# Optimization experiments

Hardware: AMD Instinct MI355X
Metric: run time of the kernel (lower is better)

## Reference

```python
import math
import jax, jax.numpy as jnp
from jax import lax
import numpy as np

D_MODEL = 1024
BATCH = 8
SEQ = 2048
DEPTH = 1
DEC_BATCH = 128
DEC_SEQ = 8

D_MIX = 2 * D_MODEL
D_M = D_MIX // 2
D_H = D_MIX - D_M
M_HEADS = 4
M_DV = D_M // M_HEADS
M_DK = M_DV // 2
CONV_W = 4
H_HEADS = 8
H_DK = D_H // H_HEADS
H_DV = D_H // H_HEADS
CHUNK = 64
EPS = 1e-6
SPLITS = (D_M, D_M, D_M, D_H, D_H, D_H, D_H)
N_IN = sum(SPLITS)
GATE_IN = 2 * M_HEADS * M_DK + D_M


def rmsnorm(x, g):
    xf = x.astype(jnp.float32)
    y = xf * lax.rsqrt(jnp.mean(xf * xf, -1, keepdims=True) + EPS)
    return y * g.astype(jnp.float32)


def layernorm(x, g):
    xf = x.astype(jnp.float32)
    mu = jnp.mean(xf, -1, keepdims=True)
    var = jnp.mean(jnp.square(xf - mu), -1, keepdims=True)
    return (xf - mu) * lax.rsqrt(var + EPS) * g.astype(jnp.float32)


def causal_conv(x, buf, w, b):
    T = x.shape[1]
    xp = jnp.concatenate([buf.astype(x.dtype), x], axis=1)
    y = sum(xp[:, j:j + T] * w[j] for j in range(CONV_W)) + b
    return y, xp[:, -(CONV_W - 1):]


def to_chunks(a, nC, L):
    return jnp.moveaxis(a.reshape(a.shape[:2] + (nC, L) + a.shape[3:]), 2, 0)


def from_chunks(a):
    a = jnp.moveaxis(a, 0, 2)
    return a.reshape(a.shape[:2] + (a.shape[2] * a.shape[3],) + a.shape[4:])


def mlstm_scan(q, k, v, ig, lf, C0, n0, m0):
    T = q.shape[2]
    L = math.gcd(T, CHUNK)
    nC = T // L
    causal = jnp.tril(jnp.ones((L, L), bool))

    def step(carry, inp):
        C, n, m = carry
        qc, kc, vc, ic, fc = inp
        b = jnp.cumsum(fc, -1)
        logD = jnp.where(causal, b[..., :, None] - b[..., None, :] + ic[..., None, :], -jnp.inf)
        m_inter = b + m[..., None]
        m_t = jnp.maximum(jnp.max(logD, -1), m_inter)
        D = jnp.exp(logD - m_t[..., None])
        g = jnp.exp(m_inter - m_t)
        s = jnp.einsum('bhtk,bhsk->bhts', qc, kc) * D
        num = jnp.einsum('bhts,bhsv->bhtv', s, vc) + g[..., None] * jnp.einsum('bhtk,bhkv->bhtv', qc, C)
        den = jnp.sum(s, -1) + g * jnp.einsum('bhtk,bhk->bht', qc, n)
        h = num / jnp.maximum(jnp.abs(den), jnp.exp(-m_t))[..., None]
        w = D[..., -1, :]
        decay = g[..., -1]
        C_new = decay[..., None, None] * C + jnp.einsum('bhs,bhsk,bhsv->bhkv', w, kc, vc)
        n_new = decay[..., None] * n + jnp.einsum('bhs,bhsk->bhk', w, kc)
        return (C_new, n_new, m_t[..., -1]), h

    xs = (to_chunks(q, nC, L), to_chunks(k, nC, L), to_chunks(v, nC, L),
          to_chunks(ig, nC, L), to_chunks(lf, nC, L))
    (C, n, m), h = lax.scan(step, (C0, n0, m0), xs)
    return from_chunks(h), C, n, m


def hgrn2_scan(q, k, v, lf, S0):
    T = q.shape[2]
    L = math.gcd(T, CHUNK)
    nC = T // L
    causal = jnp.tril(jnp.ones((L, L), bool))[:, :, None]

    def step(S, inp):
        qc, kc, vc, fc = inp
        b = jnp.cumsum(fc, 2)
        diff = b[:, :, :, None, :] - b[:, :, None, :, :]
        D = jnp.exp(jnp.where(causal, diff, -jnp.inf))
        A = jnp.einsum('bhtk,bhsk,bhtsk->bhts', qc, kc, D)
        o = jnp.einsum('bhts,bhsv->bhtv', A, vc) + jnp.einsum('bhtk,bhkv->bhtv', qc * jnp.exp(b), S)
        kd = kc * jnp.exp(b[:, :, -1:] - b)
        S_new = jnp.exp(b[:, :, -1])[..., None] * S + jnp.einsum('bhsk,bhsv->bhkv', kd, vc)
        return S_new, o

    xs = (to_chunks(q, nC, L), to_chunks(k, nC, L), to_chunks(v, nC, L), to_chunks(lf, nC, L))
    S, o = lax.scan(step, S0, xs)
    return from_chunks(o), S


def mixer_layer(x, conv_buf, C0, n0, m0, S0, lb, g_norm, w_in, conv_w, conv_b, w_q, w_k, w_v,
                w_gate, b_gate, m_ln, m_skip, h_norm, w_out):
    B, T, _ = x.shape
    dt = x.dtype
    f32 = jnp.float32
    xn = rmsnorm(x, g_norm).astype(dt)
    proj = xn @ w_in
    offs = np.cumsum((0,) + SPLITS)
    xm, zm, om, fh, qh, ih, zh = [proj[..., offs[i]:offs[i + 1]] for i in range(len(SPLITS))]

    xc, conv_new = causal_conv(xm, conv_buf, conv_w, conv_b)
    xc = jax.nn.silu(xc)
    xc_h = xc.reshape(B, T, M_HEADS, M_DV)
    xm_h = xm.reshape(B, T, M_HEADS, M_DV)
    q = jnp.einsum('bthd,hdk->bthk', xc_h, w_q)
    k = jnp.einsum('bthd,hdk->bthk', xc_h, w_k)
    v = jnp.einsum('bthd,hdv->bthv', xm_h, w_v)
    gate_in = jnp.concatenate([q.reshape(B, T, -1), k.reshape(B, T, -1), v.reshape(B, T, -1)], -1)
    gates = (gate_in @ w_gate + b_gate).astype(f32)
    ig = jnp.transpose(gates[..., :M_HEADS], (0, 2, 1))
    lf = jnp.transpose(jax.nn.log_sigmoid(gates[..., M_HEADS:]), (0, 2, 1))
    qf = jnp.transpose(q, (0, 2, 1, 3)).astype(f32) * (M_DK ** -0.5)
    kf = jnp.transpose(k, (0, 2, 1, 3)).astype(f32)
    vf = jnp.transpose(v, (0, 2, 1, 3)).astype(f32)
    hm, C1, n1, m1 = mlstm_scan(qf, kf, vf, ig, lf, C0.astype(f32), n0.astype(f32), m0.astype(f32))
    hm = layernorm(jnp.transpose(hm, (0, 2, 1, 3)), m_ln).reshape(B, T, D_M)
    hm = hm * jax.nn.sigmoid(om.astype(f32))
    hm = (hm + m_skip * xc.astype(f32)) * jax.nn.silu(zm.astype(f32))

    fl = fh.astype(f32)
    lbf = lb.astype(f32)
    logf = jnp.log(lbf + (1.0 - lbf) * jax.nn.sigmoid(fl))
    kh = (1.0 - lbf) * jax.nn.sigmoid(-fl)
    qs = jax.nn.silu(qh.astype(f32))
    heads = lambda a: jnp.transpose(a.reshape(B, T, H_HEADS, -1), (0, 2, 1, 3))
    oh, S1 = hgrn2_scan(heads(qs), heads(kh), heads(ih.astype(f32)), heads(logf), S0.astype(f32))
    oh = rmsnorm(jnp.transpose(oh, (0, 2, 1, 3)), h_norm).reshape(B, T, D_H)
    oh = oh * jax.nn.silu(zh.astype(f32))

    mix = jnp.concatenate([hm, oh], -1).astype(dt)
    y = x + mix @ w_out
    return y, conv_new, C1, n1, m1, S1


def setup_inputs(seed: int = 0) -> dict:
    key = jax.random.key(seed)
    ks = jax.random.split(key, 24)
    nrm = jax.random.normal
    f32 = jnp.float32
    b_gate = jnp.concatenate([0.1 * nrm(ks[0], (DEPTH, M_HEADS), f32),
                              3.0 + 0.1 * nrm(ks[1], (DEPTH, M_HEADS), f32)], -1)
    return {
        "x_prompt": nrm(ks[2], (BATCH, SEQ, D_MODEL), f32),
        "x_sample": nrm(ks[3], (DEC_BATCH, DEC_SEQ, D_MODEL), f32),
        "state_mlstm_conv": nrm(ks[4], (DEPTH, DEC_BATCH, CONV_W - 1, D_M), f32),
        "state_mlstm_C": nrm(ks[5], (DEPTH, DEC_BATCH, M_HEADS, M_DK, M_DV), f32),
        "state_mlstm_n": nrm(ks[6], (DEPTH, DEC_BATCH, M_HEADS, M_DK), f32),
        "state_mlstm_m": nrm(ks[7], (DEPTH, DEC_BATCH, M_HEADS), f32),
        "state_hgrn_S": nrm(ks[8], (DEPTH, DEC_BATCH, H_HEADS, H_DK, H_DV), f32),
        "g_norm": 1.0 + 0.02 * nrm(ks[9], (DEPTH, D_MODEL), f32),
        "w_in": nrm(ks[10], (DEPTH, D_MODEL, N_IN), f32) * D_MODEL ** -0.5,
        "conv_w": nrm(ks[11], (DEPTH, CONV_W, D_M), f32) * CONV_W ** -0.5,
        "conv_b": 0.02 * nrm(ks[12], (DEPTH, D_M), f32),
        "w_q": nrm(ks[13], (DEPTH, M_HEADS, M_DV, M_DK), f32) * M_DV ** -0.5,
        "w_k": nrm(ks[14], (DEPTH, M_HEADS, M_DV, M_DK), f32) * M_DV ** -0.5,
        "w_v": nrm(ks[15], (DEPTH, M_HEADS, M_DV, M_DV), f32) * M_DV ** -0.5,
        "w_gate": nrm(ks[16], (DEPTH, GATE_IN, 2 * M_HEADS), f32) * GATE_IN ** -0.5,
        "b_gate": b_gate,
        "m_ln": 1.0 + 0.02 * nrm(ks[17], (DEPTH, M_HEADS, M_DV), f32),
        "m_skip": 1.0 + 0.02 * nrm(ks[18], (DEPTH, D_M), f32),
        "lb_param": 0.5 * nrm(ks[19], (DEPTH + 1, D_H), f32),
        "h_norm": 1.0 + 0.02 * nrm(ks[20], (DEPTH, H_HEADS, H_DV), f32),
        "w_out": nrm(ks[21], (DEPTH, D_MIX, D_MODEL), f32) * D_MIX ** -0.5,
        "g_final": 1.0 + 0.02 * nrm(ks[22], (D_MODEL,), f32),
    }


def reference(x_prompt, x_sample, state_mlstm_conv, state_mlstm_C, state_mlstm_n, state_mlstm_m,
              state_hgrn_S, g_norm, w_in, conv_w, conv_b, w_q, w_k, w_v, w_gate, b_gate, m_ln,
              m_skip, lb_param, h_norm, w_out, g_final):
    f32 = jnp.float32
    lb_all = jnp.cumsum(jax.nn.softmax(lb_param.astype(f32), axis=0), axis=0)
    Bp = x_prompt.shape[0]
    zC = jnp.zeros((Bp, M_HEADS, M_DK, M_DV), f32)
    zn = jnp.zeros((Bp, M_HEADS, M_DK), f32)
    zm = jnp.zeros((Bp, M_HEADS), f32)
    zS = jnp.zeros((Bp, H_HEADS, H_DK, H_DV), f32)
    zconv = jnp.zeros((Bp, CONV_W - 1, D_M), x_prompt.dtype)
    hp, hs = x_prompt, x_sample
    p_new = [[] for _ in range(5)]
    s_new = [[] for _ in range(5)]
    for l in range(DEPTH):
        w = (lb_all[l], g_norm[l], w_in[l], conv_w[l], conv_b[l], w_q[l], w_k[l], w_v[l],
             w_gate[l], b_gate[l], m_ln[l], m_skip[l], h_norm[l], w_out[l])
        hp, *pst = mixer_layer(hp, zconv, zC, zn, zm, zS, *w)
        hs, *sst = mixer_layer(hs, state_mlstm_conv[l], state_mlstm_C[l], state_mlstm_n[l],
                               state_mlstm_m[l], state_hgrn_S[l], *w)
        for i in range(5):
            p_new[i].append(pst[i])
            s_new[i].append(sst[i])
    y_prompt = rmsnorm(hp, g_final).astype(x_prompt.dtype)
    y_sample = rmsnorm(hs, g_final).astype(x_sample.dtype)
    p_conv, p_C, p_n, p_m, p_S = [jnp.stack(a, 0) for a in p_new]
    s_conv, s_C, s_n, s_m, s_S = [jnp.stack(a, 0) for a in s_new]
    return (y_prompt, y_sample, p_conv, p_C, p_n, p_m, p_S, s_conv, s_C, s_n, s_m, s_S)
```

## Files before the change

kernel.hip:

```cpp
#include <hip/hip_runtime.h>
#include <hip/hip_cooperative_groups.h>
#include <cstdio>
namespace cg = cooperative_groups;

typedef unsigned short bf16_t;
typedef short bf16x8 __attribute__((ext_vector_type(8)));
typedef float f32x4 __attribute__((ext_vector_type(4)));
typedef float f32x16 __attribute__((ext_vector_type(16)));
typedef unsigned u32x4 __attribute__((ext_vector_type(4)));
typedef unsigned u32x2 __attribute__((ext_vector_type(2)));
#define LAS __attribute__((address_space(3)))

constexpr int NROWS_P = 16384, NROWS = 17408, DM = 1024;
constexpr size_t UB = (size_t)NROWS * 1024 * 2;
constexpr size_t WS_U0 = 0;
constexpr size_t WS_WOUT = 7 * UB;
constexpr size_t WS_WQK = WS_WOUT + 4194304;
constexpr size_t WS_WV = WS_WQK + 524288;
constexpr size_t WS_GATES = WS_WV + 524288;
constexpr size_t WS_DEN = WS_GATES + (size_t)NROWS * 32;
constexpr size_t WS_MT = WS_DEN + (size_t)NROWS * 16;
constexpr size_t WS_END = WS_MT + (size_t)NROWS * 16;
constexpr size_t YS_XN = 0, YS_WIN = UB, YS_XC = 0, YS_Q = UB, YS_K = UB + UB / 2;
constexpr size_t O_Y = 0, O_PCONV = 17825792, O_PC = 17850368, O_PN = 18898944, O_PM = 18903040, O_PS = 18903072,
                 O_SCONV = 19951648, O_SC = 20344864, O_SN = 37122080, O_SM = 37187616, O_SS = 37188128;

constexpr int LDS_BYTES = 158224;

struct Params {
    const float* x_prompt; const float* x_sample; const float* st_conv; const float* st_C; const float* st_n; const float* st_m; const float* st_S;
    const float* g_norm; const float* w_in; const float* conv_w; const float* conv_b; const float* w_q; const float* w_k; const float* w_v;
    const float* w_gate; const float* b_gate; const float* m_ln; const float* m_skip; const float* lb_param; const float* h_norm; const float* w_out; const float* g_final;
    float* out; unsigned char* ws;
};

typedef __bf16 bf16v2 __attribute__((ext_vector_type(2)));
typedef float f32x2 __attribute__((ext_vector_type(2)));
__device__ __forceinline__ unsigned cvt_pk_bf16(float lo, float hi) { const f32x2 v = {lo, hi}; const bf16v2 r = __builtin_convertvector(v, bf16v2); return __builtin_bit_cast(unsigned, r); }
__device__ __forceinline__ bf16_t f2bf(float f) { return (bf16_t)(cvt_pk_bf16(f, 0.f) & 0xffffu); }
__device__ __forceinline__ float bf2f(bf16_t v) { return __uint_as_float(((unsigned)v) << 16); }
__device__ __forceinline__ float bflo(unsigned w) { return __uint_as_float(w << 16); }
__device__ __forceinline__ float bfhi(unsigned w) { return __uint_as_float(w & 0xffff0000u); }
__device__ __forceinline__ int fresh_tid() { int t = threadIdx.x; asm volatile("" : "+v"(t)); return t; }
__device__ __forceinline__ float sigmoidf_(float x) { return __frcp_rn(1.0f + __expf(-x)); }
__device__ __forceinline__ void unpack8(const u32x4 v, float* f) { f[0] = bflo(v.x); f[1] = bfhi(v.x); f[2] = bflo(v.y); f[3] = bfhi(v.y); f[4] = bflo(v.z); f[5] = bfhi(v.z); f[6] = bflo(v.w); f[7] = bfhi(v.w); }
__device__ __forceinline__ u32x4 pack8(const float* f) { u32x4 w; w.x = cvt_pk_bf16(f[0], f[1]); w.y = cvt_pk_bf16(f[2], f[3]); w.z = cvt_pk_bf16(f[4], f[5]); w.w = cvt_pk_bf16(f[6], f[7]); return w; }

namespace pg8 {
constexpr int BM = 256, BK = 64, HALF = 128, HTB = HALF * BK * 2, STAGE_BYTES = 8 * HTB, NXCD = 8, WGM = 8;
__host__ __device__ __forceinline__ int lds_byte(int r, int c) { const int st = (r >> 4) * 2 + (c >> 5), rr = r & 15, cc = c & 31, ob = rr * 64 + cc * 2; return st * 1024 + (ob ^ (((ob >> 9) & 1) << 5)); }
__host__ __device__ __forceinline__ void stage_rc(int b, int& R, int& C) { const int st = b / 1024, sb = b % 1024, swz = sb ^ (((sb >> 9) & 1) << 5); R = (st >> 1) * 16 + swz / 64; C = (st & 1) * 32 + (swz % 64) / 2; }
__host__ __device__ __forceinline__ int perm32(int rho) { const int n = rho >> 4, i = rho & 15; return 8 * (i >> 2) + 4 * n + (i & 3); }

struct Unit { int pm, pn; const char* a; const char* b; };

template <class Epi, class Sched>
__device__ __forceinline__ void gemm_phase(LAS unsigned char* lds, const int K, const int lda, const Sched& S, const Epi& E) {
    const int tid = fresh_tid(), wid = __builtin_amdgcn_readfirstlane(tid >> 6), lane = tid & 63, wr = wid >> 2, wc = wid & 3, fr = lane & 15, fq = lane >> 4;
    const int nt = K / BK;
    unsigned voffA[2], voffB[2];
#pragma unroll
    for (int i = 0; i < 2; ++i) { int R, C; stage_rc(tid * 16 + i * 8192, R, C); const int Rb = Epi::PERM ? ((R & ~31) + perm32(R & 31)) : R;
        voffA[i] = (unsigned)(R * lda + C) * 2u; voffB[i] = (unsigned)(Rb * K + C) * 2u; }
    const size_t kstep = (size_t)(BK * 2);
    const size_t hstepA = (size_t)HALF * lda * 2, hstepB = (size_t)HALF * K * 2;
    const unsigned ldsw = (unsigned)wid * 1024u;
    const int aoff = lds_byte(wr * 64 + fr, fq * 8), boff = lds_byte(wc * 32 + fr, fq * 8);
#define PG8_SA(b, h) (((b) * 2 + (h)) * HTB)
#define PG8_SB(b, h) ((4 + (b) * 2 + (h)) * HTB)
#define PG8_STAGE(bufoff, gbase, voff) do { _Pragma("unroll") for (int _i = 0; _i < 2; ++_i) \
        __builtin_amdgcn_global_load_lds((const unsigned*)((const char*)(gbase) + (voff)[_i]), (LAS unsigned*)(lds + (bufoff) + ldsw + _i * 8192), 16, 0, 0); } while (0)
#define PG8_LDA(dst, b, h) do { _Pragma("unroll") for (int m = 0; m < 4; ++m) _Pragma("unroll") for (int k = 0; k < 2; ++k) dst[m][k] = *(const LAS bf16x8*)(lds + PG8_SA(b, h) + aoff + m * 2048 + k * 1024); } while (0)
#define PG8_LDB(dst, b, h) do { _Pragma("unroll") for (int n = 0; n < 2; ++n) _Pragma("unroll") for (int k = 0; k < 2; ++k) dst[n][k] = *(const LAS bf16x8*)(lds + PG8_SB(b, h) + boff + n * 2048 + k * 1024); } while (0)
#define PG8_MMA(ai, bj, At, Bt) do { __builtin_amdgcn_s_setprio(1); _Pragma("unroll") for (int m = 0; m < 4; ++m) _Pragma("unroll") for (int n = 0; n < 2; ++n) _Pragma("unroll") for (int k = 0; k < 2; ++k) \
        acc[ai][bj][m][n] = __builtin_amdgcn_mfma_f32_16x16x32_bf16(Bt[n][k], At[m][k], acc[ai][bj][m][n], 0, 0, 0); __builtin_amdgcn_s_setprio(0); } while (0)
#define PG8_WAIT_V(n) asm volatile("s_waitcnt vmcnt(" #n ")" ::: "memory")
#define PG8_WAIT_L(n) asm volatile("s_waitcnt lgkmcnt(" #n ")" ::: "memory")
#define PG8_BAR __builtin_amdgcn_s_barrier()
#define PG8_SCHED __builtin_amdgcn_sched_barrier(0)
    Unit cur, nxt; int ui = 0;
    if (!S.next(0, cur)) return;
    f32x4 acc[2][2][4][2];
#pragma unroll
    for (int a = 0; a < 2; ++a)
#pragma unroll
        for (int b = 0; b < 2; ++b)
#pragma unroll
            for (int m = 0; m < 4; ++m)
#pragma unroll
                for (int n = 0; n < 2; ++n) acc[a][b][m][n] = (f32x4){0.f, 0.f, 0.f, 0.f};
    bf16x8 At[4][2], B0[2][2], B1[2][2];
    const char* cA = cur.a; const char* cB = cur.b;
    PG8_STAGE(PG8_SB(0, 0), cB, voffB); PG8_STAGE(PG8_SB(0, 1), cB + hstepB, voffB); PG8_STAGE(PG8_SA(0, 0), cA, voffA); PG8_STAGE(PG8_SA(0, 1), cA + hstepA, voffA);
    if (wr == 1) PG8_BAR;
    PG8_WAIT_V(2); PG8_BAR;
    PG8_STAGE(PG8_SB(1, 0), cB + kstep, voffB); PG8_STAGE(PG8_SA(1, 0), cA + kstep, voffA); PG8_STAGE(PG8_SB(1, 1), cB + hstepB + kstep, voffB);
    PG8_WAIT_V(6); PG8_BAR;
    for (;;) {
        const bool has_next = S.next(ui + 1, nxt);
        const char* nA = has_next ? nxt.a : cA; const char* nB = has_next ? nxt.b : cB;
        for (int t = 0; t < nt; t += 2) {
            const bool last = (t == nt - 2);
            const char* a1 = cA + (size_t)(t + 1) * kstep;
            const char* a2 = last ? nA : cA + (size_t)(t + 2) * kstep; const char* b2 = last ? nB : cB + (size_t)(t + 2) * kstep;
            const char* a3 = a2 + kstep; const char* b3 = b2 + kstep;
            PG8_LDB(B0, 0, 0); PG8_LDB(B1, 0, 1); PG8_SCHED; PG8_LDA(At, 0, 0); PG8_STAGE(PG8_SA(1, 1), a1 + hstepA, voffA);
            PG8_WAIT_V(8); PG8_WAIT_L(0); PG8_BAR; PG8_MMA(0, 0, At, B0); PG8_MMA(0, 1, At, B1); PG8_BAR; PG8_SCHED;
            PG8_LDA(At, 0, 1); PG8_STAGE(PG8_SB(0, 0), b2, voffB); PG8_STAGE(PG8_SB(0, 1), b2 + hstepB, voffB); PG8_STAGE(PG8_SA(0, 0), a2, voffA);
            PG8_WAIT_V(8); PG8_WAIT_L(0); PG8_BAR; PG8_MMA(1, 0, At, B0); PG8_MMA(1, 1, At, B1); PG8_BAR; PG8_SCHED;
            PG8_LDB(B0, 1, 0); PG8_LDB(B1, 1, 1); PG8_SCHED; PG8_LDA(At, 1, 0); PG8_STAGE(PG8_SA(0, 1), a2 + hstepA, voffA);
            PG8_WAIT_V(8); PG8_WAIT_L(0); PG8_BAR; PG8_MMA(0, 0, At, B0); PG8_MMA(0, 1, At, B1); PG8_BAR; PG8_SCHED;
            PG8_LDA(At, 1, 1); PG8_STAGE(PG8_SB(1, 0), b3, voffB); PG8_STAGE(PG8_SB(1, 1), b3 + hstepB, voffB); PG8_STAGE(PG8_SA(1, 0), a3, voffA);
            PG8_WAIT_V(8); PG8_WAIT_L(0); PG8_BAR; PG8_MMA(1, 0, At, B0); PG8_MMA(1, 1, At, B1); PG8_BAR; PG8_SCHED;
        }
        E(acc, cur, wr, wc, fr, fq);
        if (!has_next) break;
#pragma unroll
        for (int a = 0; a < 2; ++a)
// ... 38 lines not shown
        u.a = A + ((size_t)u.pm * 256 * 1024 + u.pn * 256) * 2; u.b = W + (size_t)u.pn * 256 * 256 * 2; return true;
    }
};

struct EpiProj {
    static constexpr bool PERM = true;
    unsigned char* ws; const float* lbp;
    __device__ __forceinline__ void operator()(const f32x4 (&acc)[2][2][4][2], const Unit& u, int wr, int wc, int fr, int fq) const {
        const int ub = u.pn >> 2;
        bf16_t* base = (bf16_t*)(ws + (size_t)ub * UB);
        const int row0 = u.pm * BM + wr * 64 + fr, col0 = (u.pn & 3) * 256 + wc * 32 + 8 * fq;
        const int mode = (u.pm < 64) ? (ub == 3 ? 1 : (ub == 4 ? 2 : 0)) : 0;
        float lb[2][8];
        if (mode == 1) {
#pragma unroll
            for (int bj = 0; bj < 2; ++bj)
#pragma unroll
                for (int e = 0; e < 8; ++e) { const int c = col0 + bj * HALF + e; lb[bj][e] = __frcp_rn(1.0f + __expf(lbp[1024 + c] - lbp[c])); }
        }
#pragma unroll
        for (int ai = 0; ai < 2; ++ai)
#pragma unroll
            for (int m = 0; m < 4; ++m) { bf16_t* rowp = base + (size_t)(row0 + ai * HALF + m * 16) * 1024 + col0;
#pragma unroll
                for (int bj = 0; bj < 2; ++bj) { float v[8];
#pragma unroll
                    for (int e = 0; e < 4; ++e) { v[e] = acc[ai][bj][m][0][e]; v[4 + e] = acc[ai][bj][m][1][e]; }
                    if (mode == 1) {
#pragma unroll
                        for (int e = 0; e < 8; ++e) v[e] = __logf(lb[bj][e] + (1.0f - lb[bj][e]) * sigmoidf_(v[e]));
                    } else if (mode == 2) {
#pragma unroll
                        for (int e = 0; e < 8; ++e) v[e] = v[e] * sigmoidf_(v[e]);
                    }
                    *(u32x4*)(rowp + bj * HALF) = pack8(v); } }
    }
};
template <int TYPE> struct EpiQkv {
    static constexpr bool PERM = true;
    bf16_t* o;
    __device__ __forceinline__ void operator()(const f32x4 (&acc)[2][2][4][2], const Unit& u, int wr, int wc, int fr, int fq) const {
        constexpr int ld = TYPE ? 1024 : 512; constexpr size_t bjoff = TYPE ? 128 : (UB / 4);
        bf16_t* base = o + u.pn * (TYPE ? 256 : 128) + (size_t)(u.pm * BM + wr * 64 + fr) * ld + wc * 32 + 8 * fq;
#pragma unroll
        for (int ai = 0; ai < 2; ++ai)
#pragma unroll
            for (int m = 0; m < 4; ++m) { bf16_t* rowp = base + (size_t)(ai * HALF + m * 16) * ld;
#pragma unroll
                for (int bj = 0; bj < 2; ++bj) { const f32x4 v0 = acc[ai][bj][m][0], v1 = acc[ai][bj][m][1];
                    u32x4 w; w.x = cvt_pk_bf16(v0[0], v0[1]); w.y = cvt_pk_bf16(v0[2], v0[3]); w.z = cvt_pk_bf16(v1[0], v1[1]); w.w = cvt_pk_bf16(v1[2], v1[3]);
                    *(u32x4*)(rowp + bj * bjoff) = w; } }
    }
};
struct EpiOut {
    static constexpr bool PERM = false;
    float* y; const float* xp; const float* xs;
    __device__ __forceinline__ void operator()(const f32x4 (&acc)[2][2][4][2], const Unit& u, int wr, int wc, int fr, int fq) const {
        const int row0 = u.pm * BM + wr * 64 + fr, col0 = u.pn * BM + wc * 32 + 4 * fq;
        const float* xb = (u.pm < 64) ? xp : (xs - (size_t)NROWS_P * 1024);
#pragma unroll
        for (int ai = 0; ai < 2; ++ai)
#pragma unroll
            for (int m = 0; m < 4; ++m) { const size_t ro = (size_t)(row0 + ai * HALF + m * 16) * 1024 + col0;
#pragma unroll
                for (int bj = 0; bj < 2; ++bj)
#pragma unroll
                    for (int n = 0; n < 2; ++n) { const f32x4 xv = *(const f32x4*)(xb + ro + bj * HALF + n * 16); *(f32x4*)(y + ro + bj * HALF + n * 16) = acc[ai][bj][m][n] + xv; } }
    }
};
}

__device__ __forceinline__ float wave_sum(float v) {
#pragma unroll
    for (int o = 32; o >= 1; o >>= 1) v += __shfl_xor(v, o);
    return v;
}

__device__ __forceinline__ void tr_tile(LAS float* tile, const float* __restrict__ src, int ld_src, bf16_t* __restrict__ dst, int ld_dst, int r0, int c0) {
    const int tid = threadIdx.x;
    { const int tr = tid >> 4, tc = (tid & 15) * 4;
#pragma unroll
      for (int i = 0; i < 2; ++i) { const int r = tr + 32 * i; const f32x4 v = *(const f32x4*)(src + (size_t)(r0 + r) * ld_src + c0 + tc);
          tile[r * 65 + tc] = v[0]; tile[r * 65 + tc + 1] = v[1]; tile[r * 65 + tc + 2] = v[2]; tile[r * 65 + tc + 3] = v[3]; } }
    __syncthreads();
    { const int c = tid >> 3, rg = (tid & 7) * 8; float f[8];
#pragma unroll
      for (int j = 0; j < 8; ++j) f[j] = tile[(rg + j) * 65 + c];
      *(u32x4*)(dst + (size_t)(c0 + c) * ld_dst + r0 + rg) = pack8(f); }
    __syncthreads();
}

__device__ __forceinline__ void phase_prep(const Params& p, LAS unsigned char* lds) {
    LAS float* tile = (LAS float*)lds;
    bf16_t* winT = (bf16_t*)((unsigned char*)p.out + YS_WIN);
    bf16_t* woutT = (bf16_t*)(p.ws + WS_WOUT);
    bf16_t* wqkT = (bf16_t*)(p.ws + WS_WQK);
    bf16_t* wvT = (bf16_t*)(p.ws + WS_WV);
    bf16_t* xn = (bf16_t*)((unsigned char*)p.out + YS_XN);
    constexpr int T_WIN = 16 * 112, T_WOUT = 32 * 16, T_WQ = 32, T_WK = 32, T_WV = 64;
    constexpr int T_ALL = T_WIN + T_WOUT + T_WQ + T_WK + T_WV, XN_GROUPS = NROWS / 8;
    for (int w = blockIdx.x; w < T_ALL + XN_GROUPS; w += gridDim.x) {
        if (w < T_ALL) {
            int t = w;
            if (t < T_WIN) { tr_tile(tile, p.w_in, 7168, winT, 1024, (t & 15) * 64, (t >> 4) * 64); continue; }
            t -= T_WIN;
            if (t < T_WOUT) { tr_tile(tile, p.w_out, 1024, woutT, 2048, (t & 31) * 64, (t >> 5) * 64); continue; }
            t -= T_WOUT;
            if (t < T_WQ) { const int h = t >> 3, tt = t & 7; tr_tile(tile, p.w_q + (size_t)h * 256 * 128, 128, wqkT + (size_t)h * 65536, 256, (tt & 3) * 64, (tt >> 2) * 64); continue; }
            t -= T_WQ;
            if (t < T_WK) { const int h = t >> 3, tt = t & 7; tr_tile(tile, p.w_k + (size_t)h * 256 * 128, 128, wqkT + (size_t)h * 65536 + 128 * 256, 256, (tt & 3) * 64, (tt >> 2) * 64); continue; }
            t -= T_WK;
            { const int h = t >> 4, tt = t & 15; tr_tile(tile, p.w_v + (size_t)h * 65536, 256, wvT + (size_t)h * 65536, 256, (tt & 3) * 64, (tt >> 2) * 64); }
        } else {
            const int r = (w - T_ALL) * 8 + (threadIdx.x >> 6), lane = threadIdx.x & 63;
            const float* src = (r < NROWS_P) ? p.x_prompt + (size_t)r * 1024 : p.x_sample + (size_t)(r - NROWS_P) * 1024;
            f32x4 v[4]; float ss = 0.f;
#pragma unroll
            for (int i = 0; i < 4; ++i) { v[i] = *(const f32x4*)(src + lane * 4 + 256 * i); ss += v[i][0] * v[i][0] + v[i][1] * v[i][1] + v[i][2] * v[i][2] + v[i][3] * v[i][3]; }
            ss = wave_sum(ss);
            const float rstd = rsqrtf(ss * (1.0f / 1024.0f) + 1e-6f);
// ... 85 lines not shown
    const bf16_t* om = (const bf16_t*)(p.ws + WS_U0 + 2 * UB);
    const bf16_t* oh = (const bf16_t*)(p.ws + WS_U0 + 5 * UB);
    const bf16_t* zh = (const bf16_t*)(p.ws + WS_U0 + 6 * UB);
    const bf16_t* xc = (const bf16_t*)((unsigned char*)p.out + YS_XC);
    bf16_t* mix = (bf16_t*)(p.ws + WS_U0 + 3 * UB);
    const float* den = (const float*)(p.ws + WS_DEN);
    const float* mt = (const float*)(p.ws + WS_MT);
    const int tid = fresh_tid(), lane = tid & 63, wave = blockIdx.x * 8 + (tid >> 6), nw = gridDim.x * 8;
    const int c0 = lane * 16;
    for (int r = wave; r < NROWS; r += nw) {
        {
            const int h = lane >> 4;
            float x[16], t[16];
            unpack8(*(const u32x4*)(num + (size_t)r * 1024 + c0), x); unpack8(*(const u32x4*)(num + (size_t)r * 1024 + c0 + 8), x + 8);
            const float dn = den[(size_t)r * 4 + h], m = mt[(size_t)r * 4 + h];
            const float inv = __frcp_rn(fmaxf(fabsf(dn), __expf(-m)));
            float s = 0.f;
#pragma unroll
            for (int j = 0; j < 16; ++j) { x[j] *= inv; s += x[j]; }
            s += __shfl_xor(s, 1); s += __shfl_xor(s, 2); s += __shfl_xor(s, 4); s += __shfl_xor(s, 8);
            const float mu = s * (1.0f / 256.0f);
            float vs = 0.f;
#pragma unroll
            for (int j = 0; j < 16; ++j) { x[j] -= mu; vs += x[j] * x[j]; }
            vs += __shfl_xor(vs, 1); vs += __shfl_xor(vs, 2); vs += __shfl_xor(vs, 4); vs += __shfl_xor(vs, 8);
            const float rstd = rsqrtf(vs * (1.0f / 256.0f) + 1e-6f);
            unpack8(*(const u32x4*)(om + (size_t)r * 1024 + c0), t); unpack8(*(const u32x4*)(om + (size_t)r * 1024 + c0 + 8), t + 8);
#pragma unroll
            for (int j = 0; j < 16; ++j) x[j] = x[j] * rstd * p.m_ln[c0 + j] * sigmoidf_(t[j]);
            unpack8(*(const u32x4*)(xc + (size_t)r * 1024 + c0), t); unpack8(*(const u32x4*)(xc + (size_t)r * 1024 + c0 + 8), t + 8);
#pragma unroll
            for (int j = 0; j < 16; ++j) x[j] += p.m_skip[c0 + j] * t[j];
            unpack8(*(const u32x4*)(zm + (size_t)r * 1024 + c0), t); unpack8(*(const u32x4*)(zm + (size_t)r * 1024 + c0 + 8), t + 8);
#pragma unroll
            for (int j = 0; j < 16; ++j) x[j] *= t[j] * sigmoidf_(t[j]);
            *(u32x4*)(mix + (size_t)r * 2048 + c0) = pack8(x); *(u32x4*)(mix + (size_t)r * 2048 + c0 + 8) = pack8(x + 8);
        }
        {
            float x[16], t[16];
            unpack8(*(const u32x4*)(oh + (size_t)r * 1024 + c0), x); unpack8(*(const u32x4*)(oh + (size_t)r * 1024 + c0 + 8), x + 8);
            float s = 0.f;
#pragma unroll
            for (int j = 0; j < 16; ++j) s += x[j] * x[j];
            s += __shfl_xor(s, 1); s += __shfl_xor(s, 2); s += __shfl_xor(s, 4);
            const float rstd = rsqrtf(s * (1.0f / 128.0f) + 1e-6f);
            unpack8(*(const u32x4*)(zh + (size_t)r * 1024 + c0), t); unpack8(*(const u32x4*)(zh + (size_t)r * 1024 + c0 + 8), t + 8);
#pragma unroll
            for (int j = 0; j < 16; ++j) x[j] = x[j] * rstd * p.h_norm[c0 + j] * t[j] * sigmoidf_(t[j]);
            *(u32x4*)(mix + (size_t)r * 2048 + 1024 + c0) = pack8(x); *(u32x4*)(mix + (size_t)r * 2048 + 1024 + c0 + 8) = pack8(x + 8);
        }
    }
}

__device__ __forceinline__ void phase_final(const Params& p) {
    float* y = p.out + O_Y;
    const int tid = fresh_tid(), lane = tid & 63, wave = blockIdx.x * 8 + (tid >> 6), nw = gridDim.x * 8;
    for (int r = wave; r < NROWS; r += nw) {
        f32x4 v[4]; float ss = 0.f;
#pragma unroll
        for (int i = 0; i < 4; ++i) { v[i] = *(const f32x4*)(y + (size_t)r * 1024 + lane * 4 + 256 * i); ss += v[i][0] * v[i][0] + v[i][1] * v[i][1] + v[i][2] * v[i][2] + v[i][3] * v[i][3]; }
        ss = wave_sum(ss);
        const float rstd = rsqrtf(ss * (1.0f / 1024.0f) + 1e-6f);
#pragma unroll
        for (int i = 0; i < 4; ++i) { const f32x4 g = *(const f32x4*)(p.g_final + lane * 4 + 256 * i);
            *(f32x4*)(y + (size_t)r * 1024 + lane * 4 + 256 * i) = v[i] * rstd * g; }
    }
}

constexpr int QS = 272, K2S = 320, VS = 192, PS = 144;
constexpr int OFF_Q1 = 0, OFF_Q2 = 17408, OFF_KX = 34816, OFF_K2 = 52224, OFF_V = 72704, OFF_P = 84992, OFF_CT = 94208, OFF_VEC = 120320, OFF_B = 123392, OFF_TOT = 156160;
#define MFMA32(a, b, c) __builtin_amdgcn_mfma_f32_32x32x16_bf16((a), (b), (c), 0, 0, 0)
__device__ __forceinline__ int crow(int reg, int lane) { return (reg & 3) + 8 * (reg >> 2) + 4 * (lane >> 5); }
typedef short s16x4 __attribute__((ext_vector_type(4)));
__device__ __forceinline__ bf16x8 tr_frag(unsigned a0, unsigned a1) {
    s16x4 lo, hi;
    asm volatile("ds_read_b64_tr_b16 %0, %2\n\tds_read_b64_tr_b16 %1, %3\n\ts_waitcnt lgkmcnt(0)" : "=&v"(lo), "=&v"(hi) : "v"(a0), "v"(a1) : "memory");
    return (bf16x8){lo[0], lo[1], lo[2], lo[3], hi[0], hi[1], hi[2], hi[3]};
}

__device__ __forceinline__ void tr_frag4(const unsigned a0, const int S, bf16x8 (&f)[4]) {
    s16x4 r0, r1, r2, r3, r4, r5, r6, r7;
    const unsigned a1 = a0 + 4 * S, a2 = a0 + 16 * S, a3 = a0 + 20 * S, a4 = a0 + 32 * S, a5 = a0 + 36 * S, a6 = a0 + 48 * S, a7 = a0 + 52 * S;
    asm volatile("ds_read_b64_tr_b16 %0, %8\n\tds_read_b64_tr_b16 %1, %9\n\tds_read_b64_tr_b16 %2, %10\n\tds_read_b64_tr_b16 %3, %11\n\t"
                 "ds_read_b64_tr_b16 %4, %12\n\tds_read_b64_tr_b16 %5, %13\n\tds_read_b64_tr_b16 %6, %14\n\tds_read_b64_tr_b16 %7, %15\n\ts_waitcnt lgkmcnt(0)"
                 : "=&v"(r0), "=&v"(r1), "=&v"(r2), "=&v"(r3), "=&v"(r4), "=&v"(r5), "=&v"(r6), "=&v"(r7)
                 : "v"(a0), "v"(a1), "v"(a2), "v"(a3), "v"(a4), "v"(a5), "v"(a6), "v"(a7) : "memory");
    f[0] = (bf16x8){r0[0], r0[1], r0[2], r0[3], r1[0], r1[1], r1[2], r1[3]}; f[1] = (bf16x8){r2[0], r2[1], r2[2], r2[3], r3[0], r3[1], r3[2], r3[3]};
    f[2] = (bf16x8){r4[0], r4[1], r4[2], r4[3], r5[0], r5[1], r5[2], r5[3]}; f[3] = (bf16x8){r6[0], r6[1], r6[2], r6[3], r7[0], r7[1], r7[2], r7[3]};
}

template <int NT, bool IS_M>
__device__ __forceinline__ void scan_item(const Params& p, LAS unsigned char* lds, const int b, const int h, const int sl) {
    const int tid = fresh_tid(), wid = __builtin_amdgcn_readfirstlane(tid >> 6), lane = tid & 63, l31 = lane & 31, lh = lane >> 5;
    constexpr int nch = 32; const int row0 = b * 2048;
    LAS float* vec = (LAS float*)(lds + OFF_VEC);
    const unsigned ldsb = (unsigned)(size_t)lds;
    const bf16_t* gq; const bf16_t* gk; bf16_t* gv; int ldq; constexpr int ldv = 1024;
    if (IS_M) { gq = (const bf16_t*)((unsigned char*)p.out + YS_Q) + h * 128; gk = (const bf16_t*)((unsigned char*)p.out + YS_K) + h * 128; ldq = 512;
                gv = (bf16_t*)(p.ws + WS_U0) + h * 256 + sl * 64; }
    else { gq = (const bf16_t*)(p.ws + WS_U0 + 4 * UB) + h * 128; gk = (const bf16_t*)(p.ws + WS_U0 + 3 * UB) + h * 128; ldq = 1024;
           gv = (bf16_t*)(p.ws + WS_U0 + 5 * UB) + h * 128 + sl * 64; }
    const float* gates = (const float*)(p.ws + WS_GATES);
    const int kc = (tid & 15) * 8, tq = tid >> 4;
    const int dc = (tid & 7) * 8, tv = tid >> 3;
    const int trow = 8 * lh + ((lane & 15) >> 2), tcolb = (16 * ((lane >> 4) & 1) + 4 * (lane & 3)) * 2;
    if (!IS_M) { if (tid < 128) { const float p0 = p.lb_param[h * 128 + tid], p1 = p.lb_param[1024 + h * 128 + tid]; const float lb = __frcp_rn(1.0f + __expf(p1 - p0)); vec[384 + tid] = lb; vec[512 + tid] = 1.0f - lb; } }
    f32x16 st[NT];
#pragma unroll
    for (int j = 0; j < NT; ++j)
#pragma unroll
        for (int r = 0; r < 16; ++r) st[j][r] = 0.f;
    for (int i = tid; i < NT * 32 * QS / 16; i += 512) *(LAS u32x4*)(lds + OFF_CT + i * 16) = (u32x4){0u, 0u, 0u, 0u};
    if (IS_M) {
        if (tid < 64) { unsigned one = 0x3F80u; asm volatile("" : "+v"(one));
#pragma unroll
            for (int i = 0; i < 4; ++i) *(LAS u32x4*)(lds + OFF_V + tid * VS + 128 + 16 * i) = (u32x4){(i == 0) ? one : 0u, 0u, 0u, 0u}; }
    }
    LAS unsigned char* outb = lds + (IS_M ? OFF_B : OFF_CT + 64 * QS);
    LAS float* glds = (LAS float*)(lds + OFF_B + 8192); LAS float* dmt = (LAS float*)(lds + OFF_B + 8192 + 16384);
    if (IS_M) { for (int i = tid; i < 2048; i += 512) { const size_t gr = (size_t)(row0 + i) * 8; glds[2 * i] = gates[gr + h]; glds[2 * i + 1] = gates[gr + 4 + h]; } }
    __syncthreads();
    float m_run = 0.f;
    auto gate_vectors = [&](const int c) {
        LAS float* vb = vec + (c & 1) * 320;
        const float ig = glds[2 * (c * 64 + lane)], lf = glds[2 * (c * 64 + lane) + 1];
        float bc = lf;
#pragma unroll
        for (int o = 1; o < 64; o <<= 1) { const float u = __shfl_up(bc, o); if (lane >= o) bc += u; }
        const float a = ig - bc;
        float M = fmaxf(a, m_run);
#pragma unroll
        for (int o = 1; o < 64; o <<= 1) { const float u = __shfl_up(M, o); if (lane >= o) M = fmaxf(M, u); }
        const float M63 = __shfl(M, 63), b63 = __shfl(bc, 63);
        vb[lane] = a; vb[64 + lane] = M; vb[128 + lane] = __expf(M63 - M) * 0.08838834764831845f; vb[192 + lane] = __expf(a - M63);
        if (lane == 0) vb[256] = __expf(m_run - M63);
        vb[257 + lane] = bc + M;
        m_run = b63 + M63;
    };
    if (IS_M && wid == 7) gate_vectors(0);
    u32x4 rq[2], rk[2], rv;
#pragma unroll
    for (int i = 0; i < 2; ++i) { const unsigned ro = (unsigned)((row0 + tq + 32 * i) * ldq + kc); rq[i] = *(const u32x4*)(gq + ro); rk[i] = *(const u32x4*)(gk + ro); }
    rv = *(const u32x4*)(gv + (unsigned)((row0 + tv) * ldv + dc));
    __syncthreads();

#pragma unroll 1
    for (int c = 0; c < nch; ++c) {
        const int t0 = c * 64;
        const int tidc = fresh_tid(), kc = (tidc & 15) * 8, tq = tidc >> 4, dc = (tidc & 7) * 8, tv = tidc >> 3;
        LAS float* vb = vec + (c & 1) * 320;
        if (IS_M) {
#pragma unroll
            for (int i = 0; i < 2; ++i) { const int t = tq + 32 * i; float f[8], g[8];
                *(LAS u32x4*)(lds + OFF_KX + t * QS + kc * 2) = rk[i];
                unpack8(rq[i], f); const float gs = vb[128 + t];
#pragma unroll
                for (int j = 0; j < 8; ++j) g[j] = f[j] * gs;
                *(LAS u32x4*)(lds + OFF_Q1 + t * QS + kc * 2) = pack8(g);
                unpack8(rk[i], f); const float ws_ = vb[192 + t];
#pragma unroll
                for (int j = 0; j < 8; ++j) g[j] = f[j] * ws_;
                *(LAS u32x4*)(lds + OFF_K2 + t * K2S + kc * 2) = pack8(g);
            }
        } else {
            LAS float* Bf = (LAS float*)(lds + OFF_B); LAS float* tot = (LAS float*)(lds + OFF_TOT);
#pragma unroll
            for (int i = 0; i < 2; ++i) { const int t = tq + 32 * i; float f[8]; unpack8(rk[i], f);
                *(LAS f32x4*)(Bf + t * 128 + kc) = (f32x4){f[0], f[1], f[2], f[3]}; *(LAS f32x4*)(Bf + t * 128 + kc + 4) = (f32x4){f[4], f[5], f[6], f[7]}; }
            __syncthreads();
            { const int k = tid & 127, seg = tid >> 7; float run = 0.f;
#pragma unroll
              for (int t = 0; t < 16; ++t) { run += Bf[(seg * 16 + t) * 128 + k]; Bf[(seg * 16 + t) * 128 + k] = run; }
              tot[seg * 128 + k] = run; }
            __syncthreads();
            float t0s[8], t1s[8], t2s[8], bmid[8], blast[8];
#pragma unroll
            for (int j = 0; j < 8; ++j) { const int k = kc + j; t0s[j] = tot[k]; t1s[j] = tot[128 + k]; t2s[j] = tot[256 + k]; bmid[j] = Bf[31 * 128 + k] + t0s[j]; blast[j] = Bf[63 * 128 + k] + t0s[j] + t1s[j] + t2s[j]; }
            const bool hiseg = (tq >= 16);
#pragma unroll
            for (int i = 0; i < 2; ++i) { const int t = tq + 32 * i; float fq[8], ff[8], q1[8], q2[8], kx[8], k2[8];
                unpack8(rq[i], fq); unpack8(rk[i], ff);
#pragma unroll
                for (int j = 0; j < 8; ++j) {
                    const float pre = (i == 0) ? (hiseg ? t0s[j] : 0.f) : (hiseg ? t0s[j] + t1s[j] + t2s[j] : t0s[j] + t1s[j]);
                    const float bb = Bf[t * 128 + kc + j] + pre;
                    const float qv = fq[j], kv = 1.0f - __expf(ff[j]);
                    q1[j] = qv * __expf(bb - bmid[j]); q2[j] = qv * __expf(bb); kx[j] = kv * __expf(bmid[j] - bb); k2[j] = kv * __expf(blast[j] - bb);
                }
                *(LAS u32x4*)(lds + OFF_Q1 + t * QS + kc * 2) = pack8(q1);
                *(LAS u32x4*)(lds + OFF_Q2 + t * QS + kc * 2) = pack8(q2);
                *(LAS u32x4*)(lds + OFF_KX + t * QS + kc * 2) = pack8(kx);
                *(LAS u32x4*)(lds + OFF_K2 + t * K2S + kc * 2) = pack8(k2);
            }
            if (tq == 0) {
#pragma unroll
                for (int j = 0; j < 8; ++j) vec[kc + j] = __expf(blast[j]); }
        }
        *(LAS u32x4*)(lds + OFF_V + tv * VS + dc * 2) = rv;
        if (c > 0) {
            *(u32x4*)(gv + (unsigned)((row0 + t0 - 64 + tv) * ldv + dc)) = *(const LAS u32x4*)(outb + tv * 128 + dc * 2);
            if (IS_M && sl == 0 && tid < 64) { ((float*)(p.ws + WS_DEN))[(size_t)(row0 + t0 - 64 + tid) * 4 + h] = dmt[tid]; ((float*)(p.ws + WS_MT))[(size_t)(row0 + t0 - 64 + tid) * 4 + h] = vec[((c - 1) & 1) * 320 + 257 + tid]; }
        }
// ... 168 lines not shown
          const float p0 = p.lb_param[h * 128 + c + e], p1 = p.lb_param[1024 + h * 128 + c + e], lb = __frcp_rn(1.0f + __expf(p1 - p0)), sg = sigmoidf_(fl);
          fs[t * 128 + c + e] = lb + (1.0f - lb) * sg; kks[t * 128 + c + e] = (1.0f - lb) * (1.0f - sg); qss[t * 128 + c + e] = qr * sigmoidf_(qr); } }
    __syncthreads();
#pragma unroll 1
    for (int t = 0; t < 8; ++t) {
        const f32x4 v4 = bf4_to_f32(vv[t]); f32x4 part = (f32x4){0.f, 0.f, 0.f, 0.f};
#pragma unroll
        for (int i = 0; i < 8; ++i) { const int dk = t * 128 + kq * 8 + i; S[i] = S[i] * fs[dk] + v4 * kks[dk]; part += S[i] * qss[dk]; }
        *(LAS f32x4*)(red + (kq * 8 + t) * 128 + dg * 4) = part;
    }
    __syncthreads();
    if (tid < 256) { const int t = tid >> 5; f32x4 sum = (f32x4){0.f, 0.f, 0.f, 0.f};
#pragma unroll
      for (int q = 0; q < 16; ++q) sum += *(const LAS f32x4*)(red + (q * 8 + t) * 128 + dg * 4);
      u32x2 w; w.x = cvt_pk_bf16(sum[0], sum[1]); w.y = cvt_pk_bf16(sum[2], sum[3]);
      *(u32x2*)((bf16_t*)(p.ws + WS_U0 + 5 * UB) + (size_t)(row0 + t) * 1024 + h * 128 + dg * 4) = w; }
    { float* So = p.out + O_SS + (((size_t)b * 8 + h) * 128 + kq * 8) * 128 + dg * 4;
#pragma unroll
      for (int i = 0; i < 8; ++i) *(f32x4*)(So + i * 128) = S[i]; }
    __syncthreads();
}

__device__ __forceinline__ void phase_scan(const Params& p, LAS unsigned char* lds) {
    for (int it = blockIdx.x; it < 256; it += gridDim.x) {
        if (it < 128) scan_item<3, true>(p, lds, it >> 4, (it >> 2) & 3, it & 3);
        else { const int i = it - 128; scan_item<2, false>(p, lds, i >> 4, (i >> 1) & 7, i & 1); }
    }
    for (int it = blockIdx.x; it < 1536; it += gridDim.x) {
        if (it < 512) sample_mlstm(p, lds, it >> 2, it & 3);
        else { const int i = it - 512; sample_hgrn(p, lds, i >> 3, i & 7); }
    }
}

template <int PH> __device__ __forceinline__ void run_phase(const Params& p, LAS unsigned char* lds) {
    if constexpr (PH == 0) phase_prep(p, lds);
    if constexpr (PH == 1) {
        pg8::TileOrder S; S.init(NROWS, 7168, 1024, 1024, gridDim.x, blockIdx.x, (unsigned char*)p.out + YS_XN, (unsigned char*)p.out + YS_WIN);
        pg8::EpiProj E{p.ws, p.lb_param};
        pg8::gemm_phase(lds, 1024, 1024, S, E);
    }
    if constexpr (PH == 2) phase_conv(p);
    if constexpr (PH == 3) {
        { pg8::QkvOrder<0> S{(int)gridDim.x, (int)blockIdx.x, (const char*)p.out + YS_XC, (const char*)p.ws + WS_WQK};
          pg8::EpiQkv<0> E{(bf16_t*)((unsigned char*)p.out + YS_Q)};
          pg8::gemm_phase(lds, 256, 1024, S, E); }
        { pg8::QkvOrder<1> S{(int)gridDim.x, (int)blockIdx.x, (const char*)p.ws + WS_U0, (const char*)p.ws + WS_WV};
          pg8::EpiQkv<1> E{(bf16_t*)(p.ws + WS_U0)};
          pg8::gemm_phase(lds, 256, 1024, S, E); }
    }
    if constexpr (PH == 4) phase_gates(p, lds);
    if constexpr (PH == 5) phase_scan(p, lds);
    if constexpr (PH == 6) phase_post(p);
    if constexpr (PH == 7) {
        pg8::TileOrder S; S.init(NROWS, 1024, 2048, 2048, gridDim.x, blockIdx.x, p.ws + WS_U0 + 3 * UB, p.ws + WS_WOUT);
        pg8::EpiOut E{p.out + O_Y, p.x_prompt, p.x_sample};
        pg8::gemm_phase(lds, 2048, 2048, S, E);
    }
    if constexpr (PH == 8) phase_final(p);
}

#define XB_XCNT(j)  (64 * (j))
#define XB_XSUB(j)  (1024 + 64 * (j))
#define XB_XGEN(j)  (2048 + 64 * (j))
#define XB_TOP      3072
#define XB_TOPGEN   3136
#define XB_WORDS    3200
__device__ __forceinline__ unsigned xb_ld(unsigned* p) { return __hip_atomic_load(p, __ATOMIC_RELAXED, __HIP_MEMORY_SCOPE_AGENT); }
__device__ __forceinline__ unsigned xb_add(unsigned* p, unsigned v) { return __hip_atomic_fetch_add(p, v, __ATOMIC_RELAXED, __HIP_MEMORY_SCOPE_AGENT); }
__device__ __forceinline__ unsigned xb_xcc_id() { return (unsigned)__builtin_amdgcn_s_getreg((3 << 11) | 20) & 0xFu; }
#define XB_SPIN(cond) do { unsigned _sp = 0; while (cond) { __builtin_amdgcn_s_sleep(1); if (++_sp > (1u << 22)) break; } } while (0)
__device__ __forceinline__ void grid_barrier(unsigned* bar, volatile LAS unsigned* st) {
    asm volatile("s_waitcnt vmcnt(0)" ::: "memory");
    __syncthreads();
    if (threadIdx.x == 0) {
        __builtin_amdgcn_s_waitcnt(0);
        const unsigned x = st[0], nloc = st[1], nx = st[2];
        const unsigned old = xb_add(&bar[XB_XSUB(x)], 1u), gen = old / nloc;
        if (old + 1u == (gen + 1u) * nloc) {
            __builtin_amdgcn_fence(__ATOMIC_RELEASE, "agent");
            asm volatile("s_waitcnt vmcnt(0)" ::: "memory");
            const unsigned og = xb_add(&bar[XB_TOP], 1u), tg = og / nx;
            if (og + 1u == (tg + 1u) * nx) xb_add(&bar[XB_TOPGEN], 1u);
            else XB_SPIN(xb_ld(&bar[XB_TOPGEN]) == tg);
            __builtin_amdgcn_fence(__ATOMIC_ACQUIRE, "agent");
            xb_add(&bar[XB_XGEN(x)], 1u);
            asm volatile("s_waitcnt vmcnt(0)" ::: "memory");
        } else {
            XB_SPIN(xb_ld(&bar[XB_XGEN(x)]) == gen);
            __builtin_amdgcn_fence(__ATOMIC_ACQUIRE, "agent");
            asm volatile("s_waitcnt vmcnt(0)" ::: "memory");
        }
    }
    __syncthreads();
}
#ifndef MK_ONE
#define MK_ONE 1
#endif
#if MK_ONE
__global__ void __launch_bounds__(512, 2) fwd_megakernel(Params p) {
    extern __shared__ __attribute__((aligned(16))) unsigned char smem[];
    LAS unsigned char* lds = (LAS unsigned char*)smem;
    cg::grid_group grid = cg::this_grid();
    unsigned* bar = (unsigned*)(p.ws + WS_END);
    volatile LAS unsigned* st = (volatile LAS unsigned*)(lds + LDS_BYTES - 16);
    if (threadIdx.x == 0) { const unsigned x = xb_xcc_id(); st[0] = x; (void)xb_add(&bar[XB_XCNT(x)], 1u); }
    run_phase<0>(p, lds); grid.sync();
    if (threadIdx.x == 0) { unsigned cnt = 0, mine = 1;
        for (unsigned j = 0; j < 16; ++j) { const unsigned c = xb_ld(&bar[XB_XCNT(j)]); cnt += (c > 0u) ? 1u : 0u; if (j == st[0]) mine = c; }
        st[1] = mine > 0u ? mine : 1u; st[2] = cnt > 0u ? cnt : 1u; }
    run_phase<1>(p, lds); grid_barrier(bar, st);
    run_phase<2>(p, lds); grid_barrier(bar, st);
    run_phase<3>(p, lds); grid_barrier(bar, st);
    run_phase<4>(p, lds); grid_barrier(bar, st);
    run_phase<5>(p, lds); grid_barrier(bar, st);
    run_phase<6>(p, lds); grid_barrier(bar, st);
    run_phase<7>(p, lds); grid_barrier(bar, st);
    run_phase<8>(p, lds);
}
#else
template <int PH> __global__ void __launch_bounds__(512, 2) phase_kernel(Params p) {
    extern __shared__ __attribute__((aligned(16))) unsigned char smem[];
    run_phase<PH>(p, (LAS unsigned char*)smem);
}
template <int PH> static void launch_phase(const Params& p, int grid, hipStream_t stream) {
    static bool attr = false;
    if (!attr) { (void)hipFuncSetAttribute((const void*)phase_kernel<PH>, hipFuncAttributeMaxDynamicSharedMemorySize, LDS_BYTES); attr = true; }
    hipLaunchKernelGGL(phase_kernel<PH>, dim3(grid), dim3(512), LDS_BYTES, stream, p);
}
#endif

extern "C" void kernel_launch(void* const* d_in, const int* in_sizes, int n_in, void* d_out, int out_size, void* d_ws, size_t ws_size, hipStream_t stream) {
    static int grid_blocks = 0;
    if (grid_blocks == 0) {
        if (n_in != 22 || ws_size < WS_END + 12800) { fprintf(stderr, "kernel_launch: unexpected n_in %d / ws_size %zu\n", n_in, ws_size); grid_blocks = -1; return; }
        int dev = 0, cus = 0;
        (void)hipGetDevice(&dev);
        (void)hipDeviceGetAttribute(&cus, hipDeviceAttributeMultiprocessorCount, dev);
#if MK_ONE
        int per_cu = 0;
        if (hipFuncSetAttribute((const void*)fwd_megakernel, hipFuncAttributeMaxDynamicSharedMemorySize, LDS_BYTES) != hipSuccess) { fprintf(stderr, "kernel_launch: hipFuncSetAttribute failed\n"); grid_blocks = -1; return; }
        (void)hipOccupancyMaxActiveBlocksPerMultiprocessor(&per_cu, (const void*)fwd_megakernel, 512, LDS_BYTES);
        if (per_cu < 1) per_cu = 1;
        grid_blocks = cus * per_cu;
#else
        grid_blocks = cus;
#endif
    }
    if (grid_blocks < 0) return;
    Params p{};
    const float** f = (const float**)&p;
    for (int i = 0; i < 22; ++i) f[i] = (const float*)d_in[i];
    p.out = (float*)d_out; p.ws = (unsigned char*)d_ws;
#if MK_ONE
    (void)hipMemsetAsync((unsigned char*)d_ws + WS_END, 0, 12800, stream);
    void* args[] = {&p};
    hipError_t e = hipLaunchCooperativeKernel((const void*)fwd_megakernel, dim3(grid_blocks), dim3(512), args, LDS_BYTES, stream);
    if (e != hipSuccess) fprintf(stderr, "cooperative launch failed: %s (grid %d)\n", hipGetErrorString(e), grid_blocks);
#else
    launch_phase<0>(p, grid_blocks, stream); launch_phase<1>(p, grid_blocks, stream); launch_phase<2>(p, grid_blocks, stream);
    launch_phase<3>(p, grid_blocks, stream); launch_phase<4>(p, grid_blocks, stream); launch_phase<5>(p, grid_blocks, stream);
    launch_phase<6>(p, grid_blocks, stream); launch_phase<7>(p, grid_blocks, stream); launch_phase<8>(p, grid_blocks, stream);
#endif
}
```

Measured before the change: 891.7 us.

## Split-K the decode-row output GEMM and overlap it with prompt final norm

The output projection GEMM now covers only the prompt rows. The 1024 decode rows (4x4 tiles) are computed in a new phase by 64 blocks using a 4-way split-K into fp32 partial buffers, while the remaining blocks run the final RMSNorm on the prompt rows. An extra phase then sums the residual and the four partials and applies the final norm to the decode rows. This targets tail imbalance in the output GEMM wave, at the cost of one more grid barrier and extra partial-buffer traffic.

```diff
diff --git a/kernel.hip b/kernel.hip
--- a/kernel.hip
+++ b/kernel.hip
@@ -55,15 +55,15 @@
 struct Unit { int pm, pn; const char* a; const char* b; };
 
 template <class Epi, class Sched>
-__device__ __forceinline__ void gemm_phase(LAS unsigned char* lds, const int K, const int lda, const Sched& S, const Epi& E) {
+__device__ __forceinline__ void gemm_phase(LAS unsigned char* lds, const int K, const int lda, const Sched& S, const Epi& E, const int ldb_ = 0) {
     const int tid = fresh_tid(), wid = __builtin_amdgcn_readfirstlane(tid >> 6), lane = tid & 63, wr = wid >> 2, wc = wid & 3, fr = lane & 15, fq = lane >> 4;
     const int nt = K / BK;
     unsigned voffA[2], voffB[2];
 #pragma unroll
     for (int i = 0; i < 2; ++i) { int R, C; stage_rc(tid * 16 + i * 8192, R, C); const int Rb = Epi::PERM ? ((R & ~31) + perm32(R & 31)) : R;
-        voffA[i] = (unsigned)(R * lda + C) * 2u; voffB[i] = (unsigned)(Rb * K + C) * 2u; }
+        voffA[i] = (unsigned)(R * lda + C) * 2u; voffB[i] = (unsigned)(Rb * (ldb_ ? ldb_ : K) + C) * 2u; }
     const size_t kstep = (size_t)(BK * 2);
-    const size_t hstepA = (size_t)HALF * lda * 2, hstepB = (size_t)HALF * K * 2;
+    const size_t hstepA = (size_t)HALF * lda * 2, hstepB = (size_t)HALF * (ldb_ ? ldb_ : K) * 2;
     const unsigned ldsw = (unsigned)wid * 1024u;
     const int aoff = lds_byte(wr * 64 + fr, fq * 8), boff = lds_byte(wc * 32 + fr, fq * 8);
 #define PG8_SA(b, h) (((b) * 2 + (h)) * HTB)
@@ -208,12 +208,35 @@
                     *(u32x4*)(rowp + bj * bjoff) = w; } }
     }
 };
+struct TailOrder {
+    int c; const char* A; const char* Bt;
+    __device__ bool next(int i, Unit& u) const {
+        if (i > 0 || c >= 64) return false;
+        const int un = c >> 2, sl = c & 3; u.pm = un & 3; u.pn = (un >> 2) | (sl << 4);
+        u.a = A + (size_t)u.pm * 256 * 2048 * 2 + sl * 1024; u.b = Bt + (size_t)(un >> 2) * 256 * 2048 * 2 + sl * 1024; return true;
+    }
+};
+struct EpiPart {
+    static constexpr bool PERM = false;
+    float* part;
+    __device__ __forceinline__ void operator()(const f32x4 (&acc)[2][2][4][2], const Unit& u, int wr, int wc, int fr, int fq) const {
+        const int row0 = u.pm * BM + wr * 64 + fr, col0 = (u.pn & 15) * BM + wc * 32 + 4 * fq;
+        float* o = part + (size_t)(u.pn >> 4) * 1024 * 1024;
+#pragma unroll
+        for (int ai = 0; ai < 2; ++ai)
+#pragma unroll
+            for (int m = 0; m < 4; ++m) { const size_t ro = (size_t)(row0 + ai * HALF + m * 16) * 1024 + col0;
+#pragma unroll
+                for (int bj = 0; bj < 2; ++bj)
+#pragma unroll
+                    for (int n = 0; n < 2; ++n) *(f32x4*)(o + ro + bj * HALF + n * 16) = acc[ai][bj][m][n]; }
+    }
+};
 struct EpiOut {
     static constexpr bool PERM = false;
-    float* y; const float* xp; const float* xs;
+    float* y; const float* x;
     __device__ __forceinline__ void operator()(const f32x4 (&acc)[2][2][4][2], const Unit& u, int wr, int wc, int fr, int fq) const {
         const int row0 = u.pm * BM + wr * 64 + fr, col0 = u.pn * BM + wc * 32 + 4 * fq;
-        const float* xb = (u.pm < 64) ? xp : (xs - (size_t)NROWS_P * 1024);
 #pragma unroll
         for (int ai = 0; ai < 2; ++ai)
 #pragma unroll
@@ -221,7 +244,7 @@
 #pragma unroll
                 for (int bj = 0; bj < 2; ++bj)
 #pragma unroll
-                    for (int n = 0; n < 2; ++n) { const f32x4 xv = *(const f32x4*)(xb + ro + bj * HALF + n * 16); *(f32x4*)(y + ro + bj * HALF + n * 16) = acc[ai][bj][m][n] + xv; } }
+                    for (int n = 0; n < 2; ++n) { const f32x4 xv = *(const f32x4*)(x + ro + bj * HALF + n * 16); *(f32x4*)(y + ro + bj * HALF + n * 16) = acc[ai][bj][m][n] + xv; } }
     }
 };
 }
@@ -413,13 +436,18 @@
     }
 }
 
-__device__ __forceinline__ void phase_final(const Params& p) {
+template <bool PARTS>
+__device__ __forceinline__ void phase_final(const Params& p, const int rbeg, const int rend, const int blk0, const int nblk) {
     float* y = p.out + O_Y;
-    const int tid = fresh_tid(), lane = tid & 63, wave = blockIdx.x * 8 + (tid >> 6), nw = gridDim.x * 8;
-    for (int r = wave; r < NROWS; r += nw) {
+    const int tid = fresh_tid(), lane = tid & 63, wave = ((int)blockIdx.x - blk0) * 8 + (tid >> 6), nw = nblk * 8;
+    for (int r = rbeg + wave; r < rend; r += nw) {
         f32x4 v[4]; float ss = 0.f;
 #pragma unroll
-        for (int i = 0; i < 4; ++i) { v[i] = *(const f32x4*)(y + (size_t)r * 1024 + lane * 4 + 256 * i); ss += v[i][0] * v[i][0] + v[i][1] * v[i][1] + v[i][2] * v[i][2] + v[i][3] * v[i][3]; }
+        for (int i = 0; i < 4; ++i) {
+            if (PARTS) { const size_t o = (size_t)(r - NROWS_P) * 1024 + lane * 4 + 256 * i; const float* pt = (const float*)(p.ws + WS_U0);
+                v[i] = *(const f32x4*)(p.x_sample + o) + *(const f32x4*)(pt + o) + *(const f32x4*)(pt + 1048576 + o) + *(const f32x4*)(pt + 2 * 1048576 + o) + *(const f32x4*)(pt + 3 * 1048576 + o); }
+            else v[i] = *(const f32x4*)(y + (size_t)r * 1024 + lane * 4 + 256 * i);
+            ss += v[i][0] * v[i][0] + v[i][1] * v[i][1] + v[i][2] * v[i][2] + v[i][3] * v[i][3]; }
         ss = wave_sum(ss);
         const float rstd = rsqrtf(ss * (1.0f / 1024.0f) + 1e-6f);
 #pragma unroll
@@ -508,7 +536,6 @@
 #pragma unroll 1
     for (int c = 0; c < nch; ++c) {
         const int t0 = c * 64;
-        const int tidc = fresh_tid(), kc = (tidc & 15) * 8, tq = tidc >> 4, dc = (tidc & 7) * 8, tv = tidc >> 3;
         LAS float* vb = vec + (c & 1) * 320;
         if (IS_M) {
 #pragma unroll
@@ -783,11 +810,18 @@
     if constexpr (PH == 5) phase_scan(p, lds);
     if constexpr (PH == 6) phase_post(p);
     if constexpr (PH == 7) {
-        pg8::TileOrder S; S.init(NROWS, 1024, 2048, 2048, gridDim.x, blockIdx.x, p.ws + WS_U0 + 3 * UB, p.ws + WS_WOUT);
-        pg8::EpiOut E{p.out + O_Y, p.x_prompt, p.x_sample};
+        pg8::TileOrder S; S.init(NROWS_P, 1024, 2048, 2048, gridDim.x, blockIdx.x, p.ws + WS_U0 + 3 * UB, p.ws + WS_WOUT);
+        pg8::EpiOut E{p.out + O_Y, p.x_prompt};
         pg8::gemm_phase(lds, 2048, 2048, S, E);
     }
-    if constexpr (PH == 8) phase_final(p);
+    if constexpr (PH == 8) {
+        if (blockIdx.x < 64) {
+            pg8::TailOrder S{(int)blockIdx.x, (const char*)p.ws + WS_U0 + 3 * UB + (size_t)NROWS_P * 2048 * 2, (const char*)p.ws + WS_WOUT};
+            pg8::EpiPart E{(float*)(p.ws + WS_U0)};
+            pg8::gemm_phase(lds, 512, 2048, S, E, 2048);
+        } else phase_final<false>(p, 0, NROWS_P, 64, (int)gridDim.x - 64);
+    }
+    if constexpr (PH == 9) phase_final<true>(p, NROWS_P, NROWS, 0, (int)gridDim.x);
 }
 
 #define XB_XCNT(j)  (64 * (j))
@@ -846,7 +880,8 @@
     run_phase<5>(p, lds); grid_barrier(bar, st);
     run_phase<6>(p, lds); grid_barrier(bar, st);
     run_phase<7>(p, lds); grid_barrier(bar, st);
-    run_phase<8>(p, lds);
+    run_phase<8>(p, lds); grid_barrier(bar, st);
+    run_phase<9>(p, lds);
 }
 #else
 template <int PH> __global__ void __launch_bounds__(512, 2) phase_kernel(Params p) {
@@ -890,6 +925,6 @@
 #else
     launch_phase<0>(p, grid_blocks, stream); launch_phase<1>(p, grid_blocks, stream); launch_phase<2>(p, grid_blocks, stream);
     launch_phase<3>(p, grid_blocks, stream); launch_phase<4>(p, grid_blocks, stream); launch_phase<5>(p, grid_blocks, stream);
-    launch_phase<6>(p, grid_blocks, stream); launch_phase<7>(p, grid_blocks, stream); launch_phase<8>(p, grid_blocks, stream);
+    launch_phase<6>(p, grid_blocks, stream); launch_phase<7>(p, grid_blocks, stream); launch_phase<8>(p, grid_blocks, stream); launch_phase<9>(p, grid_blocks, stream);
 #endif
 }
```

Measured after the change: 848.4 us. -4.9%, faster.
